# Performance work log

Measured on AMD Instinct MI355X. Metric: run time of the kernel, lower is better.

The kernel has to match this reference:

```python
import math
import jax, jax.numpy as jnp
from jax import lax

D_MODEL = 1024
BATCH = 16
SEQ = 2048
DEPTH = 1

GRID_W = 64
CTX_LEN = 256

N_HEADS = 8
N_KV_HEADS = 2
HEAD_DIM = 128
ATTN_DIM = N_HEADS * HEAD_DIM
KV_DIM = N_KV_HEADS * HEAD_DIM
Q_BLOCK = 128
ROPE_THETA = 10000.0
ROPE_AXIS_DIM = HEAD_DIM // 2

SSM_DIM = 512
SSM_GROUP = 16
N_SSM_GROUPS = SSM_DIM // SSM_GROUP
SSM_STATE = 64
N_DIRECTIONS = 2
DT_MIN = 1e-3
DT_MAX = 1e-1

N_BRANCHES = 2
Q_END = ATTN_DIM
K_END = Q_END + KV_DIM
V_END = K_END + KV_DIM
U_END = V_END + SSM_DIM
D_IN = U_END + N_BRANCHES * D_MODEL

D_FF = 2816
CONV_W = 3

N_MOD = 6
EPS = 1e-6


def _rmsnorm(x, w):
    xf = x.astype(jnp.float32)
    y = xf * lax.rsqrt(jnp.mean(xf * xf, axis=-1, keepdims=True) + EPS)
    return (y * w.astype(jnp.float32)).astype(x.dtype)


def _modulate(h, shift, scale):
    return h * (1.0 + scale) + shift


def _heads(t, n_heads):
    b, l, _ = t.shape
    return t.reshape(b, l, n_heads, HEAD_DIM).transpose(0, 2, 1, 3)


def _tokens(t):
    b, n, l, dh = t.shape
    return t.transpose(0, 2, 1, 3).reshape(b, l, n * dh)


def _rope_tables(rows, cols):
    inv_freq = ROPE_THETA ** (-jnp.arange(0, ROPE_AXIS_DIM, 2, dtype=jnp.float32) / ROPE_AXIS_DIM)
    ang = jnp.concatenate([rows[:, None] * inv_freq, cols[:, None] * inv_freq], axis=-1)
    return jnp.cos(ang), jnp.sin(ang)


def _apply_rope(t, cos, sin):
    tf = t.astype(jnp.float32).reshape(*t.shape[:-1], HEAD_DIM // 2, 2)
    t0, t1 = tf[..., 0], tf[..., 1]
    out = jnp.stack([t0 * cos - t1 * sin, t0 * sin + t1 * cos], axis=-1)
    return out.reshape(t.shape).astype(t.dtype)


def _gqa_sweep(q, k, v):
    b, h, lq, dh = q.shape
    rep = h // N_KV_HEADS
    nblk = lq // Q_BLOCK
    qb = jnp.moveaxis(q.reshape(b, N_KV_HEADS, rep, nblk, Q_BLOCK, dh), 3, 0)
    scale = 1.0 / math.sqrt(HEAD_DIM)

    def one_block(q_blk):
        s = jnp.einsum('bkgqd,bktd->bkgqt', q_blk, k).astype(jnp.float32) * scale
        p = jax.nn.softmax(s, axis=-1).astype(v.dtype)
        return jnp.einsum('bkgqt,bktd->bkgqd', p, v)

    o = lax.map(one_block, qb)
    return jnp.moveaxis(o, 0, 3).reshape(b, h, lq, dh)


def _zoh(lam_re, lam_im, log_dt, b_re, b_im):
    lam_re = lam_re.astype(jnp.float32)
    lam_im = lam_im.astype(jnp.float32)
    b_re = b_re.astype(jnp.float32)
    b_im = b_im.astype(jnp.float32)
    dt = jnp.exp(log_dt.astype(jnp.float32))[:, None]
    mag = jnp.exp(lam_re * dt)
    ang = lam_im * dt
    abar_re = mag * jnp.cos(ang)
    abar_im = mag * jnp.sin(ang)
    den = lam_re * lam_re + lam_im * lam_im
    nr = abar_re - 1.0
    ni = abar_im
    f_re = (nr * lam_re + ni * lam_im) / den
    f_im = (ni * lam_re - nr * lam_im) / den
    bbar_re = f_re[..., None] * b_re - f_im[..., None] * b_im
    bbar_im = f_re[..., None] * b_im + f_im[..., None] * b_re
    return abar_re, abar_im, bbar_re, bbar_im


def _ssm_combine(first, second):
    a_re, a_im, x_re, x_im = first
    b_re, b_im, y_re, y_im = second
    return (a_re * b_re - a_im * b_im,
            a_re * b_im + a_im * b_re,
            b_re * x_re - b_im * x_im + y_re,
            b_re * x_im + b_im * x_re + y_im)


def _s5_direction(u_ctx, u_lat, lam_re, lam_im, log_dt, b_re, b_im, reverse):
    abar_re, abar_im, bbar_re, bbar_im = _zoh(lam_re, lam_im, log_dt, b_re, b_im)

    def drive(u):
        return (jnp.einsum('blgp,gnp->blgn', u, bbar_re),
                jnp.einsum('blgp,gnp->blgn', u, bbar_im))

    def scan(bu_re, bu_im):
        l = bu_re.shape[1]
        a_re = jnp.broadcast_to(abar_re, (1, l) + abar_re.shape)
        a_im = jnp.broadcast_to(abar_im, (1, l) + abar_im.shape)
        _, _, s_re, s_im = lax.associative_scan(
            _ssm_combine, (a_re, a_im, bu_re, bu_im), reverse=reverse, axis=1)
        return s_re, s_im

    ctx_end = 0 if reverse else -1
    lat_start = -1 if reverse else 0
    sc_re, sc_im = scan(*drive(u_ctx))
    s0_re, s0_im = sc_re[:, ctx_end], sc_im[:, ctx_end]
    bl_re, bl_im = drive(u_lat)
    bl_re = bl_re.at[:, lat_start].add(abar_re * s0_re - abar_im * s0_im)
    bl_im = bl_im.at[:, lat_start].add(abar_re * s0_im + abar_im * s0_re)
    sl_re, sl_im = scan(bl_re, bl_im)
    return sl_re, sl_im, sc_re, sc_im


def _s5_readout(s_re, s_im, c_re, c_im):
    y = (jnp.einsum('blgn,gpn->blgp', s_re, c_re.astype(jnp.float32))
         - jnp.einsum('blgn,gpn->blgp', s_im, c_im.astype(jnp.float32)))
    return y.reshape(y.shape[0], y.shape[1], SSM_DIM)


def _s5_bidirectional(u_lat, u_ctx, lam_re, lam_im, log_dt, b_re, b_im, c_re, c_im, d_skip, with_ctx_out):
    b, l, _ = u_lat.shape
    lc = u_ctx.shape[1]
    ul = u_lat.astype(jnp.float32).reshape(b, l, N_SSM_GROUPS, SSM_GROUP)
    uc = u_ctx.astype(jnp.float32).reshape(b, lc, N_SSM_GROUPS, SSM_GROUP)
    d = d_skip.astype(jnp.float32)
    y_lat = u_lat.astype(jnp.float32) * d
    ctx_terms = [u_ctx.astype(jnp.float32) * d] if with_ctx_out else []
    for direction in range(N_DIRECTIONS):
        sl_re, sl_im, sc_re, sc_im = _s5_direction(
            uc, ul, lam_re[direction], lam_im[direction], log_dt[direction],
            b_re[direction], b_im[direction], reverse=(direction == 1))
        y_lat = y_lat + _s5_readout(sl_re, sl_im, c_re[direction], c_im[direction])
        if with_ctx_out:
            ctx_terms.append(_s5_readout(sc_re, sc_im, c_re[direction], c_im[direction]))
    y_ctx = sum(ctx_terms).astype(u_ctx.dtype) if with_ctx_out else None
    return y_lat.astype(u_lat.dtype), y_ctx


def _merge_branches(attn_tok, ssm_tok, g, w_attn_br, w_glu, w_out):
    p_attn = attn_tok @ w_attn_br
    glu_a, glu_b = jnp.split(jax.nn.gelu(ssm_tok) @ w_glu, 2, axis=-1)
    p_ssm = glu_a * jax.nn.sigmoid(glu_b)
    g_attn, g_ssm = jnp.split(g, N_BRANCHES, axis=-1)
    return (jax.nn.sigmoid(g_attn) * p_attn + jax.nn.sigmoid(g_ssm) * p_ssm) @ w_out


def _conv_ffn(h, w_up, conv_w, conv_b, w_down):
    z = h @ w_up
    l = z.shape[1]
    pad = CONV_W // 2
    zp = jnp.pad(z, ((0, 0), (pad, pad), (0, 0)))
    z = sum(zp[:, j:j + l] * conv_w[j] for j in range(CONV_W)) + conv_b
    val, gate = jnp.split(z, 2, axis=-1)
    return (jax.nn.silu(gate) * val) @ w_down


def setup_inputs(seed: int = 0) -> dict:
    key = jax.random.key(seed)
    ks = jax.random.split(key, 32)
    f32 = jnp.float32
    G, N, P = N_SSM_GROUPS, SSM_STATE, SSM_GROUP

    def nrm(k, shape, scale):
        return jax.random.normal(k, shape, f32) * scale

    n_idx = jnp.arange(N, dtype=f32)
    lam_re = -0.5 + nrm(ks[10], (DEPTH, N_DIRECTIONS, G, N), 0.01)
    lam_im = math.pi * n_idx + nrm(ks[11], (DEPTH, N_DIRECTIONS, G, N), 0.01)
    log_dt = jax.random.uniform(ks[12], (DEPTH, N_DIRECTIONS, G), f32,
                                math.log(DT_MIN), math.log(DT_MAX))
    return {
        'x': nrm(ks[0], (BATCH, SEQ, D_MODEL), 1.0),
        'c': nrm(ks[1], (BATCH, D_MODEL), 1.0),
        'ctx': nrm(ks[2], (BATCH, CTX_LEN, D_MODEL), 1.0),
        'c_ctx': nrm(ks[3], (D_MODEL,), 1.0),
        'w_mod': nrm(ks[4], (DEPTH, D_MODEL, N_MOD * D_MODEL), 0.5 * D_MODEL ** -0.5),
        'b_mod': nrm(ks[5], (DEPTH, N_MOD * D_MODEL), 0.02),
        'norm1_w': 1.0 + nrm(ks[6], (DEPTH, D_MODEL), 0.02),
        'norm2_w': 1.0 + nrm(ks[7], (DEPTH, D_MODEL), 0.02),
        'w_in': nrm(ks[8], (DEPTH, D_MODEL, D_IN), D_MODEL ** -0.5),
        'q_norm_w': 1.0 + nrm(ks[9], (DEPTH, HEAD_DIM), 0.02),
        'k_norm_w': 1.0 + nrm(ks[13], (DEPTH, HEAD_DIM), 0.02),
        'w_attn_br': nrm(ks[14], (DEPTH, ATTN_DIM, D_MODEL), ATTN_DIM ** -0.5),
        'ssm_lambda_re': lam_re,
        'ssm_lambda_im': lam_im,
        'ssm_log_dt': log_dt,
        'ssm_b_re': nrm(ks[15], (DEPTH, N_DIRECTIONS, G, N, P), (2 * P) ** -0.5),
        'ssm_b_im': nrm(ks[16], (DEPTH, N_DIRECTIONS, G, N, P), (2 * P) ** -0.5),
        'ssm_c_re': nrm(ks[17], (DEPTH, N_DIRECTIONS, G, P, N), (2 * N) ** -0.5),
        'ssm_c_im': nrm(ks[18], (DEPTH, N_DIRECTIONS, G, P, N), (2 * N) ** -0.5),
        'ssm_d': nrm(ks[19], (DEPTH, SSM_DIM), 1.0),
        'w_glu': nrm(ks[20], (DEPTH, SSM_DIM, 2 * D_MODEL), SSM_DIM ** -0.5),
        'w_out': nrm(ks[21], (DEPTH, D_MODEL, D_MODEL), D_MODEL ** -0.5),
        'w_up': nrm(ks[22], (DEPTH, D_MODEL, 2 * D_FF), D_MODEL ** -0.5),
        'conv_w': nrm(ks[23], (DEPTH, CONV_W, 2 * D_FF), CONV_W ** -0.5),
        'conv_b': nrm(ks[24], (DEPTH, 2 * D_FF), 0.02),
        'w_down': nrm(ks[25], (DEPTH, D_FF, D_MODEL), D_FF ** -0.5),
        'final_norm_w': 1.0 + nrm(ks[26], (D_MODEL,), 0.02),
    }


def reference(x, c, ctx, c_ctx, w_mod, b_mod, norm1_w, norm2_w, w_in, q_norm_w, k_norm_w,
              w_attn_br, ssm_lambda_re, ssm_lambda_im, ssm_log_dt, ssm_b_re, ssm_b_im,
              ssm_c_re, ssm_c_im, ssm_d, w_glu, w_out, w_up, conv_w, conv_b, w_down,
              final_norm_w):
    l = x.shape[1]
    ROWS = l // GRID_W
    rows = jnp.repeat(jnp.arange(ROWS, dtype=jnp.float32), GRID_W)
    cols = jnp.tile(jnp.arange(GRID_W, dtype=jnp.float32), ROWS)
    cos, sin = _rope_tables(rows, cols)

    for layer in range(DEPTH):
        update_ctx = layer < DEPTH - 1
        mod = jax.nn.silu(c) @ w_mod[layer] + b_mod[layer]
        mod_c = jax.nn.silu(c_ctx) @ w_mod[layer] + b_mod[layer]
        sh1, sc1, g1, sh2, sc2, g2 = jnp.split(mod[:, None, :], N_MOD, axis=-1)
        csh1, csc1, cg1, csh2, csc2, cg2 = jnp.split(mod_c, N_MOD, axis=-1)
        w_in_l = w_in[layer]

        h = _modulate(_rmsnorm(x, norm1_w[layer]), sh1, sc1)
        hc = _modulate(_rmsnorm(ctx, norm1_w[layer]), csh1, csc1)
        q, k, v, u, g = jnp.split(h @ w_in_l, (Q_END, K_END, V_END, U_END), axis=-1)
        kc, vc, uc = jnp.split(hc @ w_in_l[:, Q_END:U_END], (KV_DIM, 2 * KV_DIM), axis=-1)

        q = _apply_rope(_rmsnorm(_heads(q, N_HEADS), q_norm_w[layer]), cos, sin)
        k = _apply_rope(_rmsnorm(_heads(k, N_KV_HEADS), k_norm_w[layer]), cos, sin)
        v = _heads(v, N_KV_HEADS)
        kc = _rmsnorm(_heads(kc, N_KV_HEADS), k_norm_w[layer])
        vc = _heads(vc, N_KV_HEADS)
        attn_tok = _tokens(_gqa_sweep(q, jnp.concatenate([kc, k], axis=2),
                                      jnp.concatenate([vc, v], axis=2)))

        y_ssm, y_ssm_c = _s5_bidirectional(
            u, uc, ssm_lambda_re[layer], ssm_lambda_im[layer], ssm_log_dt[layer],
            ssm_b_re[layer], ssm_b_im[layer], ssm_c_re[layer], ssm_c_im[layer], ssm_d[layer],
            with_ctx_out=update_ctx)

        x_mix = _merge_branches(attn_tok, y_ssm, g, w_attn_br[layer], w_glu[layer], w_out[layer])
        x = x + g1 * x_mix

        h2 = _modulate(_rmsnorm(x, norm2_w[layer]), sh2, sc2)
# ... rest of the reference not shown
```

## Files before the change

kernel.hip:

```cpp
#include <hip/hip_runtime.h>
#include <cstdio>
#include <cstdint>

typedef unsigned short bf16_t;
typedef short bf16x8 __attribute__((ext_vector_type(8)));
typedef short s16x4 __attribute__((ext_vector_type(4)));
typedef float f32x4 __attribute__((ext_vector_type(4)));
typedef float f32x16 __attribute__((ext_vector_type(16)));
typedef unsigned u32x4 __attribute__((ext_vector_type(4)));
typedef unsigned u32x2 __attribute__((ext_vector_type(2)));
typedef float f32x2 __attribute__((ext_vector_type(2)));

constexpr int NB = 16, SEQ = 2048, DM = 1024, LC = 256, LKV = LC + SEQ;
constexpr int ML = NB * SEQ, MC = NB * LC, MT = ML + MC;
constexpr int DIN = 4096, DFF = 2816, NUP = 2 * DFF;
constexpr int NG = 32, NS = 64, PG = 16;
constexpr int TCH = 32, NCH = SEQ / TCH, KCAT = TCH * PG + 256;
constexpr int UROWS = 1280;
constexpr float EPS = 1e-6f;

constexpr size_t MiB = 1u << 20;
constexpr size_t WS_CTL = 0, WS_MOD = 1 * MiB;
constexpr size_t WS_WIN = 16 * MiB, WS_WBR = 24 * MiB, WS_WGLU = 26 * MiB, WS_WOUT = 28 * MiB, WS_WUP = 30 * MiB, WS_WDN = 41 * MiB;
constexpr size_t WS_H = 48 * MiB;
constexpr size_t WS_Q = 120 * MiB;
constexpr size_t WS_K = 184 * MiB;
constexpr size_t WS_V = 202 * MiB;
constexpr size_t WS_UCAT = 220 * MiB;
constexpr size_t WS_SG = 280 * MiB;
constexpr size_t WS_O = 408 * MiB;
constexpr size_t WS_SSM = 472 * MiB;
constexpr size_t WS_A32 = 2 * MiB;
constexpr size_t OUT_W1 = 0, OUT_B3 = 8 * MiB, OUT_L = 32 * MiB;
constexpr size_t WS_YTMP = 48 * MiB;
constexpr size_t WS_GLU = 48 * MiB;
constexpr size_t WS_MG = 184 * MiB;
constexpr size_t WS_H2 = 48 * MiB;
constexpr size_t WS_A = 112 * MiB;
constexpr size_t WS_HALO = 288 * MiB;
constexpr size_t WS_XS = 300 * MiB;
constexpr size_t WS_XS2 = 301 * MiB;
constexpr size_t WS_NEED = 512 * MiB;

__device__ __forceinline__ int opaque_tid(int wave) { int t = wave * 64 + (int)__builtin_amdgcn_mbcnt_hi(~0u, __builtin_amdgcn_mbcnt_lo(~0u, 0u)); asm volatile("" : "+v"(t)); return t; }
__device__ __forceinline__ float bf2f(bf16_t v) { return __uint_as_float(((unsigned)v) << 16); }
__device__ __forceinline__ bf16_t f2bf(float f) { unsigned u = __float_as_uint(f); u += 0x7fffu + ((u >> 16) & 1u); return (bf16_t)(u >> 16); }
__device__ __forceinline__ float sigmoidf_(float x) { return 1.f / (1.f + __expf(-x)); }
__device__ __forceinline__ float siluf_(float x) { return x / (1.f + __expf(-x)); }
__device__ __forceinline__ float gelu_tanh(float x) { const float u = 0.7978845608028654f * (x + 0.044715f * x * x * x); return x / (1.f + __expf(-2.f * u)); }
__device__ __forceinline__ float wave_sum(float v) {
#pragma unroll
    for (int o = 1; o < 64; o <<= 1) v += __shfl_xor(v, o);
    return v;
}
__device__ __forceinline__ size_t ucat_idx(int b, int t, int ch) { const int g = ch >> 4, q = ch & 15, c = t >> 5, j = t & 31; return ((size_t)(g * UROWS + b * NCH + c)) * KCAT + j * PG + q; }
__device__ __forceinline__ size_t ucat_ctx_idx(int b, int tc, int ch) { const int g = ch >> 4, q = ch & 15, c = tc >> 5, j = tc & 31; return ((size_t)(g * UROWS + 1024 + b * 8 + c)) * KCAT + j * PG + q; }

__device__ __forceinline__ void qk_norm_rope_row(bf16_t* p, const float* __restrict__ w, int pos, int lane) {
    const unsigned raw = *(const unsigned*)(p + 2 * lane);
    const float v0 = bf2f((bf16_t)(raw & 0xffff)), v1 = bf2f((bf16_t)(raw >> 16));
    const float rs = rsqrtf(wave_sum(v0 * v0 + v1 * v1) * (1.f / 128.f) + EPS);
    float y0 = v0 * rs * w[2 * lane], y1 = v1 * rs * w[2 * lane + 1];
    if (pos >= 0) {
        const float coord = (lane < 32) ? (float)(pos >> 6) : (float)(pos & 63);
        const float invf = exp2f(-(float)(2 * (lane & 31)) * (13.287712379549449f / 64.f));
        const float ang = coord * invf; const float cs = cosf(ang), sn = sinf(ang);
        const float o0 = y0 * cs - y1 * sn, o1 = y0 * sn + y1 * cs; y0 = o0; y1 = o1;
    }
    *(unsigned*)(p + 2 * lane) = (unsigned)f2bf(y0) | ((unsigned)f2bf(y1) << 16);
}
namespace att {
constexpr int D = 128, NW = 8, QBLK = 32, KVBLK = 64;
constexpr float SCALE = 0.088388347648318440f;
constexpr float THR = 8.f;
constexpr int LDQ = 1024, LDK = 256, LDO = 1024;
constexpr size_t SHM_V = KVBLK * D * 2, SHM_K = KVBLK * D * 2, SHM_ATTN = 2 * SHM_V + 2 * SHM_K + NW * 64 * 4;
#define KSWZ(row, colB) ((row) * 256 + ((colB) ^ (((row) & 7) << 4)))
#define SBAR() __builtin_amdgcn_sched_barrier(0)
__device__ __forceinline__ int crow(int r, int hi) { return (r & 3) + 8 * (r >> 2) + 4 * hi; }
__device__ __forceinline__ unsigned cvtpk(float lo, float hi) { unsigned r; asm volatile("v_cvt_pk_bf16_f32 %0, %1, %2" : "=v"(r) : "v"(lo), "v"(hi)); return r; }
__device__ __forceinline__ void partialSM(f32x16& p0, f32x16& p1, float& m_reg, float& mn, float& alpha) {
    constexpr float C = SCALE * 1.4426950408889634f;
    float pmax = p0[0]; for (int r = 1; r < 16; ++r) pmax = fmaxf(pmax, p0[r]); for (int r = 0; r < 16; ++r) pmax = fmaxf(pmax, p1[r]);
    { auto rr = __builtin_amdgcn_permlane32_swap(__float_as_uint(pmax), __float_as_uint(pmax), false, false);
      pmax = fmaxf(__uint_as_float(rr[0]), __uint_as_float(rr[1])); }
    if (__builtin_expect(__all(pmax - m_reg <= THR / SCALE), 1)) { mn = m_reg; alpha = 1.f; }
    else { mn = fmaxf(m_reg, pmax); alpha = __builtin_amdgcn_exp2f((m_reg - mn) * C); m_reg = mn; }
    float mnC = -mn * C;
    for (int r = 0; r < 16; ++r) p0[r] = fmaf(p0[r], C, mnC); for (int r = 0; r < 16; ++r) p1[r] = fmaf(p1[r], C, mnC);
    for (int r = 0; r < 16; ++r) p0[r] = __builtin_amdgcn_exp2f(p0[r]);
}
__device__ __forceinline__ void finishSM(f32x16& p0, f32x16& p1, float alpha, float& l_reg, bf16x8& pa0, bf16x8& pa1, bf16x8& pa2, bf16x8& pa3) {
    for (int r = 0; r < 16; ++r) p1[r] = __builtin_amdgcn_exp2f(p1[r]);
    float ps = 0; for (int r = 0; r < 16; ++r) ps += p0[r]; for (int r = 0; r < 16; ++r) ps += p1[r];
    { auto rr = __builtin_amdgcn_permlane32_swap(__float_as_uint(ps), __float_as_uint(ps), false, false);
      ps = __uint_as_float(rr[0]) + __uint_as_float(rr[1]); }
    l_reg = l_reg * alpha + ps;
// ... 22 lines not shown
    const s16x4 l0 = tr_read<v_rd_off(D0, 0, 0)>(vb), h0 = tr_read<v_rd_off(D0, 0, 1)>(vb), l1 = tr_read<v_rd_off(D0, 1, 0)>(vb), h1 = tr_read<v_rd_off(D0, 1, 1)>(vb);
    const s16x4 l2 = tr_read<v_rd_off(D0, 2, 0)>(vb), h2 = tr_read<v_rd_off(D0, 2, 1)>(vb), l3 = tr_read<v_rd_off(D0, 3, 0)>(vb), h3 = tr_read<v_rd_off(D0, 3, 1)>(vb);
    asm volatile("s_waitcnt lgkmcnt(0)" ::: "memory"); SBAR();
#define PK(L, H) (bf16x8){L[0], L[1], L[2], L[3], H[0], H[1], H[2], H[3]}
    od = __builtin_amdgcn_mfma_f32_32x32x16_bf16(pa0, PK(l0, h0), od, 0, 0, 0);
    od = __builtin_amdgcn_mfma_f32_32x32x16_bf16(pa1, PK(l1, h1), od, 0, 0, 0);
    od = __builtin_amdgcn_mfma_f32_32x32x16_bf16(pa2, PK(l2, h2), od, 0, 0, 0);
    od = __builtin_amdgcn_mfma_f32_32x32x16_bf16(pa3, PK(l3, h3), od, 0, 0, 0);
#undef PK
}
__device__ __forceinline__ void pv_d0(f32x16* o, int vb, bf16x8 pa0, bf16x8 pa1, bf16x8 pa2, bf16x8 pa3) {
    pv_one<0>(o[0], vb, pa0, pa1, pa2, pa3); pv_one<1>(o[1], vb, pa0, pa1, pa2, pa3); pv_one<2>(o[2], vb, pa0, pa1, pa2, pa3); pv_one<3>(o[3], vb, pa0, pa1, pa2, pa3);
}
__device__ __forceinline__ void attn_dense_body(const bf16_t* __restrict__ Qb, const bf16_t* __restrict__ Kh, const bf16_t* __restrict__ Vh, bf16_t* __restrict__ Ob, int seq, char* lds, int wave_id) {
    const int tid = opaque_tid(wave_id), wid = tid >> 6, lane = tid & 63, r32 = lane & 31, hi = lane >> 5;
    bf16_t* V_lds = (bf16_t*)lds; bf16_t* K_lds = (bf16_t*)(lds + 2 * SHM_V);
    float* ws = (float*)(lds + 2 * SHM_V + 2 * SHM_K) + wid * 64; float* li_l = ws; float* al_l = ws + 32;
    float m_reg = -1e30f, l_reg = 0; f32x16 o[4] = {}; bf16x8 qr[8];
    const bf16_t* Qw = Qb + (long)(wid * QBLK + r32) * LDQ + hi * 8;
#pragma unroll
    for (int d0 = 0; d0 < 8; ++d0) qr[d0] = *reinterpret_cast<const bf16x8*>(Qw + d0 * 16);
    const int sr = tid >> 4, sc = (tid & 15) * 8, vst0 = v_st(sr, sc), vst1 = v_st(32 + sr, sc);
    const int vb0 = (int)(uintptr_t)V_lds + v_rd_base(lane);
    struct { bf16x8 vs0, vs1, ks0, ks1; } sr_[2];
#define SLOAD(i, k0) do { sr_[i].vs0 = *reinterpret_cast<const bf16x8*>(&Vh[(long)((k0) + sr) * LDK + sc]); sr_[i].vs1 = *reinterpret_cast<const bf16x8*>(&Vh[(long)((k0) + 32 + sr) * LDK + sc]); \
    sr_[i].ks0 = *reinterpret_cast<const bf16x8*>(&Kh[(long)((k0) + sr) * LDK + sc]); sr_[i].ks1 = *reinterpret_cast<const bf16x8*>(&Kh[(long)((k0) + 32 + sr) * LDK + sc]); } while (0)
#define SWRITE(b, i) do { *(bf16x8*)((char*)V_lds + (b) * SHM_V + vst0) = sr_[i].vs0;          \
    *(bf16x8*)((char*)V_lds + (b) * SHM_V + vst1) = sr_[i].vs1; int kc = sc * 2;               \
    *(bf16x8*)((char*)K_lds + (b) * SHM_K + KSWZ(sr, kc)) = sr_[i].ks0;                       \
    *(bf16x8*)((char*)K_lds + (b) * SHM_K + KSWZ(32 + sr, kc)) = sr_[i].ks1; } while (0)
#define SWAIT() asm volatile("s_waitcnt vmcnt(4)" ::: "memory")
#define RESC(a) do { if (__any((a) < 1.f)) { if (hi == 0) al_l[r32] = (a); asm volatile("s_waitcnt lgkmcnt(0)" ::: "memory"); \
    for (int d = 0; d < 4; ++d) for (int r = 0; r < 16; ++r) o[d][r] *= al_l[crow(r, hi)]; } } while (0)
    f32x16 pA0, pA1, pB0, pB1; float mnA, mnB, alA, alB; bf16x8 pa0, pa1, pa2, pa3; const int NT = seq / KVBLK;
    constexpr int SE = 0, SO = 1;
    SLOAD(SE, 0); asm volatile("s_waitcnt vmcnt(0)" ::: "memory"); SWRITE(0, SE); __syncthreads();
    qkt(pA0, pA1, K_lds, qr, r32, hi); partialSM(pA0, pA1, m_reg, mnA, alA);
    SLOAD(SO, KVBLK); if (2 < NT) SLOAD(SE, 2 * KVBLK);
    SWAIT(); SWRITE(1, SO); __syncthreads();
    for (int j = 1; j + 1 < NT; j += 2) {
        SBAR(); qkt(pB0, pB1, (bf16_t*)((char*)K_lds + SHM_K), qr, r32, hi);
        finishSM(pA0, pA1, alA, l_reg, pa0, pa1, pa2, pa3); SBAR();
        SLOAD(SO, (j + 2) * KVBLK); SBAR();
        pv_d0(o, vb0, pa0, pa1, pa2, pa3); partialSM(pB0, pB1, m_reg, mnB, alB);
        __syncthreads(); SWAIT(); SWRITE(0, SE);
        RESC(alB); __syncthreads();
        SBAR(); qkt(pA0, pA1, K_lds, qr, r32, hi);
        finishSM(pB0, pB1, alB, l_reg, pa0, pa1, pa2, pa3); SBAR();
        if (j + 3 < NT) SLOAD(SE, (j + 3) * KVBLK); SBAR();
        pv_d0(o, vb0 + (int)SHM_V, pa0, pa1, pa2, pa3); partialSM(pA0, pA1, m_reg, mnA, alA);
        __syncthreads(); SWAIT(); SWRITE(1, SO);
        RESC(alA); __syncthreads();
    }
    SBAR(); qkt(pB0, pB1, (bf16_t*)((char*)K_lds + SHM_K), qr, r32, hi);
    finishSM(pA0, pA1, alA, l_reg, pa0, pa1, pa2, pa3); SBAR();
    pv_d0(o, vb0, pa0, pa1, pa2, pa3); partialSM(pB0, pB1, m_reg, mnB, alB);
    __syncthreads(); RESC(alB);
    finishSM(pB0, pB1, alB, l_reg, pa0, pa1, pa2, pa3); SBAR();
    pv_d0(o, vb0 + (int)SHM_V, pa0, pa1, pa2, pa3);
    { const int tid2 = opaque_tid(wave_id), lane2 = tid2 & 63, r32b = lane2 & 31, hib = lane2 >> 5;
      float* li2 = (float*)(lds + 2 * SHM_V + 2 * SHM_K) + wave_id * 64;
      if (hib == 0) li2[r32b] = l_reg; asm volatile("s_waitcnt lgkmcnt(0)" ::: "memory");
      float rli[16];
#pragma unroll
      for (int r = 0; r < 16; ++r) rli[r] = __builtin_amdgcn_rcpf(li2[crow(r, hib)]);
      bf16_t* Ow = Ob + (long)(wave_id * QBLK) * LDO;
#pragma unroll
      for (int r = 0; r < 16; ++r) { int orow = crow(r, hib);
          for (int d0 = 0; d0 < 4; ++d0) Ow[(long)orow * LDO + d0 * 32 + r32b] = f2bf(o[d0][r] * rli[r]); } }
    __syncthreads();
#undef SLOAD
#undef SWRITE
// ... 42 lines not shown

#include <hip/hip_cooperative_groups.h>
namespace cg = cooperative_groups;
#define LAS __attribute__((address_space(3)))
#define GAS __attribute__((address_space(1)))

namespace pg8 {
constexpr int BM = 256, BK = 64, HALF = 128, HTB = HALF * BK * 2, STAGE_BYTES = 8 * HTB, NXCD = 8, WGM = 8;
__host__ __device__ __forceinline__ int lds_byte(int r, int c) { const int st = (r >> 4) * 2 + (c >> 5), rr = r & 15, cc = c & 31, ob = rr * 64 + cc * 2; return st * 1024 + (ob ^ (((ob >> 9) & 1) << 5)); }
__host__ __device__ __forceinline__ void stage_rc(int b, int& R, int& C) { const int st = b / 1024, sb = b % 1024, swz = sb ^ (((sb >> 9) & 1) << 5); R = (st >> 1) * 16 + swz / 64; C = (st & 1) * 32 + (swz % 64) / 2; }
__host__ __device__ __forceinline__ int perm32(int rho) { const int n = rho >> 4, i = rho & 15; return 8 * (i >> 2) + 4 * n + (i & 3); }
struct Unit { int pm, pn, grp; };
struct Gemm { const bf16_t* A; const bf16_t* Bt; int lda, ldb, K; size_t a_grp, b_grp; int amode; };
struct StaticOrder {
    int nM, nN, nwg, G, c;
    __device__ __forceinline__ void init(int nM_, int nN_, int G_, int c_) { nM = nM_; nN = nN_; nwg = nM * nN; G = G_; c = c_; }
    __device__ __forceinline__ bool next(int i, Unit& u) const {
        const long L = (long)i * G + c; if (L >= nwg) return false;
        int wgid = (int)L; { const int q = nwg / NXCD, r = nwg % NXCD, xcd = wgid % NXCD, off = wgid / NXCD; wgid = (xcd < r ? xcd * (q + 1) : r * (q + 1) + (xcd - r) * q) + off; }
        const int nig = WGM * nN, gid = wgid / nig, fm = gid * WGM, gsz = (nM - fm) < WGM ? (nM - fm) : WGM;
        u.pm = fm + ((wgid % nig) % gsz); u.pn = (wgid % nig) / gsz; u.grp = 0; return true;
    }
};
__device__ __forceinline__ unsigned cvt_pk_bf16(float lo, float hi) { unsigned r; asm volatile("v_cvt_pk_bf16_f32 %0, %1, %2" : "=v"(r) : "v"(lo), "v"(hi)); return r; }
#define EPI_ROWS_BF16(ROWPTR, BJSTRIDE, XF) do { \
    _Pragma("unroll") for (int ai = 0; ai < 2; ++ai) _Pragma("unroll") for (int m = 0; m < 4; ++m) { const int row = row0 + ai * HALF + m * 16; bf16_t* rp = (ROWPTR); \
        _Pragma("unroll") for (int bj = 0; bj < 2; ++bj) { f32x4 v0 = acc[ai][bj][m][0], v1 = acc[ai][bj][m][1]; \
            _Pragma("unroll") for (int j = 0; j < 4; ++j) { v0[j] = XF(v0[j]); v1[j] = XF(v1[j]); } \
            u32x4 w; w.x = cvt_pk_bf16(v0[0], v0[1]); w.y = cvt_pk_bf16(v0[2], v0[3]); w.z = cvt_pk_bf16(v1[0], v1[1]); w.w = cvt_pk_bf16(v1[2], v1[3]); \
            *(u32x4*)(rp + (size_t)bj * (BJSTRIDE)) = w; } } } while (0)
template <class Epi, class Sched, bool ALIGN_EPI = true, bool SP2 = true>
__device__ __forceinline__ void gemm_phase(LAS unsigned char* lds, const Gemm g, const Sched& S, const Epi& E, int wave_id) {
    const int tid = opaque_tid(wave_id), wid = __builtin_amdgcn_readfirstlane(tid >> 6), lane = tid & 63, wr = wid >> 2, wc = wid & 3, fr = lane & 15, fq = lane >> 4;
    const int K = g.K, nt = K / BK;
    unsigned voffA[2], voffB[2];
#pragma unroll
    for (int i = 0; i < 2; ++i) { int R, C; stage_rc(tid * 16 + i * 8192, R, C); const int Rb = Epi::PERM ? ((R & ~31) + perm32(R & 31)) : R;
        voffA[i] = g.amode == 1 ? (unsigned)((((C >> 4) * 1024 + (R >> 5)) * 512 + (R & 31) * 16 + (C & 15)) * 2) : (unsigned)(R * g.lda + C) * 2u; voffB[i] = (unsigned)(Rb * g.ldb + C) * 2u; }
    const size_t kstep = (size_t)(BK * 2), kstepA = g.amode == 1 ? (size_t)4 * 1024 * 512 * 2 : kstep;
    const size_t hstepA = g.amode == 1 ? (size_t)4 * 512 * 2 : (size_t)HALF * g.lda * 2, hstepB = (size_t)HALF * g.ldb * 2;
    const size_t tstepA = 2 * hstepA, tstepB = 2 * hstepB;
    const unsigned ldsw = (unsigned)wid * 1024u;
    const int aoff = lds_byte(wr * 64 + fr, fq * 8), boff = lds_byte(wc * 32 + fr, fq * 8);
#define PG8_SA(b, h) (((b) * 2 + (h)) * HTB)
#define PG8_SB(b, h) ((4 + (b) * 2 + (h)) * HTB)
#define PG8_STAGE(bufoff, gbase, voff) do { _Pragma("unroll") for (int _i = 0; _i < 2; ++_i) \
        __builtin_amdgcn_global_load_lds((const unsigned*)((const char*)(gbase) + (voff)[_i]), (LAS unsigned*)(lds + (bufoff) + ldsw + _i * 8192), 16, 0, 0); } while (0)
#define PG8_LDA(dst, b, h) do { _Pragma("unroll") for (int m = 0; m < 4; ++m) _Pragma("unroll") for (int k = 0; k < 2; ++k) dst[m][k] = *(const LAS bf16x8*)(lds + PG8_SA(b, h) + aoff + m * 2048 + k * 1024); } while (0)
#define PG8_LDB(dst, b, h) do { _Pragma("unroll") for (int n = 0; n < 2; ++n) _Pragma("unroll") for (int k = 0; k < 2; ++k) dst[n][k] = *(const LAS bf16x8*)(lds + PG8_SB(b, h) + boff + n * 2048 + k * 1024); } while (0)
#define PG8_MMA(ai, bj, At, Bt) do { __builtin_amdgcn_s_setprio(1); _Pragma("unroll") for (int m = 0; m < 4; ++m) _Pragma("unroll") for (int n = 0; n < 2; ++n) _Pragma("unroll") for (int k = 0; k < 2; ++k) \
        acc[ai][bj][m][n] = __builtin_amdgcn_mfma_f32_16x16x32_bf16(Bt[n][k], At[m][k], acc[ai][bj][m][n], 0, 0, 0); __builtin_amdgcn_s_setprio(0); } while (0)
#define PG8_WAIT_V(n) asm volatile("s_waitcnt vmcnt(" #n ")" ::: "memory")
#define PG8_WAIT_L(n) asm volatile("s_waitcnt lgkmcnt(" #n ")" ::: "memory")
#define PG8_BAR __builtin_amdgcn_s_barrier()
#define PG8_SCHED __builtin_amdgcn_sched_barrier(0)
    Unit cur, nxt; int ui = 0;
    if (!S.next(0, cur)) return;
    f32x4 acc[2][2][4][2];
#pragma unroll
    for (int a = 0; a < 2; ++a)
#pragma unroll
// ... 143 lines not shown
            asm volatile("s_waitcnt vmcnt(0)" ::: "memory");
        }
    }
    __syncthreads();
}

constexpr int MK_LDS = 147456;
constexpr int NWV = 8;
#ifndef MK_HI
#define MK_HI 16
#endif
#ifndef S5_NAIVE
#define S5_NAIVE 0
#endif
#ifndef USE_XBAR
#define USE_XBAR 1
#endif
#ifndef REPMASK
#define REPMASK 0x0
#endif
#define REPS(k) for (int rep_ = 0; rep_ <= ((REPMASK >> (k)) & 1); ++rep_)
struct MkArgs { const float* in[27]; float* out; unsigned char* ws; int ph_lo, ph_hi; };

__device__ __forceinline__ unsigned pk2(float lo, float hi) { return (unsigned)f2bf(lo) | ((unsigned)f2bf(hi) << 16); }
template <int MAP> __device__ __forceinline__ void transpose_item(const float* __restrict__ W, int K, int N, bf16_t* __restrict__ WT, LAS float* scr, int item, int lane) {
    const int nblk = N / 32, kb = item / nblk, nb = item % nblk, k0 = 64 * kb, n0 = 32 * nb;
#pragma unroll 8
    for (int i = 0; i < 32; ++i) { const int kk = 2 * i + (lane >> 5); scr[kk * 33 + (lane & 31)] = W[(size_t)(k0 + kk) * N + n0 + (lane & 31)]; }
    asm volatile("s_waitcnt lgkmcnt(0)" ::: "memory");
    const int c = lane & 7;
#pragma unroll
    for (int j = 0; j < 4; ++j) { const int n = (lane >> 3) + 8 * j; const LAS float* s = scr + (8 * c) * 33 + n;
        u32x4 o; o.x = pk2(s[0 * 33], s[1 * 33]); o.y = pk2(s[2 * 33], s[3 * 33]); o.z = pk2(s[4 * 33], s[5 * 33]); o.w = pk2(s[6 * 33], s[7 * 33]);
        int dr = n0 + n; if (MAP == 1) { const int cc = dr >= DFF ? dr - DFF : dr; dr = (cc >> 7) * 256 + (dr >= DFF ? 128 : 0) + (cc & 127); }
        if (MAP == 2) { const int cc = dr & 1023; dr = (cc >> 7) * 256 + (dr >= 1024 ? 128 : 0) + (cc & 127); }
        *(u32x4*)(WT + (size_t)dr * K + k0 + 8 * c) = o; }
    asm volatile("s_waitcnt lgkmcnt(0)" ::: "memory");
}
__device__ __forceinline__ void norm_mod_rows4(const float* __restrict__ src, const float* __restrict__ w, const float* __restrict__ sh, const float* __restrict__ sc, bf16_t* __restrict__ dst, int lane) {
    f32x4 v[4][4]; float ss[4];
#pragma unroll
    for (int r = 0; r < 4; ++r)
#pragma unroll
        for (int j = 0; j < 4; ++j) v[r][j] = *(const f32x4*)(src + (size_t)r * DM + j * 256 + lane * 4);
#pragma unroll
    for (int r = 0; r < 4; ++r) { float s = 0.f;
#pragma unroll
// ... 116 lines not shown
};
struct EpiResidFast {
    static constexpr bool PERM = false; const float* base; float* out; const float* gate;
    EPI_NOPRE
    __device__ __forceinline__ void operator()(const f32x4 (&acc)[2][2][4][2], const pg8::Unit& u, int wr, int wc, int fr, int fq, const Pre& pre_) const {
        using namespace pg8; const int row0 = u.pm * BM + wr * 64 + fr, col0 = u.pn * BM + wc * 32 + 4 * fq;
        const float* gp = gate + (size_t)((u.pm * BM) / SEQ) * 6144 + col0;
        f32x4 gv[2][2];
#pragma unroll
        for (int bj = 0; bj < 2; ++bj)
#pragma unroll
            for (int n = 0; n < 2; ++n) gv[bj][n] = *(const f32x4*)(gp + bj * HALF + n * 16);
#pragma unroll
        for (int ai = 0; ai < 2; ++ai)
#pragma unroll
            for (int m = 0; m < 4; ++m) { const size_t off = (size_t)(row0 + ai * HALF + m * 16) * 1024 + col0;
#pragma unroll
                for (int bj = 0; bj < 2; ++bj)
#pragma unroll
                    for (int n = 0; n < 2; ++n) { const f32x4 bs = *(const f32x4*)(base + off + bj * HALF + n * 16); *(f32x4*)(out + off + bj * HALF + n * 16) = bs + gv[bj][n] * acc[ai][bj][m][n]; }
                asm volatile("" ::: "memory"); }
    }
};
template <int CTRL> __device__ __forceinline__ float dppf(float x) { return __builtin_bit_cast(float, __builtin_amdgcn_update_dpp(0, __builtin_bit_cast(int, x), CTRL, 0xf, 0xf, false)); }
struct EpiUpConv {
    static constexpr bool PERM = true;
    struct Pre { f32x2 v; };
    __device__ __forceinline__ Pre pre(const pg8::Unit& u, int p, int lane) const { const int c = u.pn * 128 + lane * 2;
        const float* sp = p < 3 ? cw + p * NUP + c : p == 3 ? cb + c : p < 7 ? cw + (p - 4) * NUP + DFF + c : cb + DFF + c; Pre r; r.v = *(const f32x2*)sp; return r; }
    bf16_t* A; float* HALO; const float* cw; const float* cb; LAS float* Bd; LAS float* Pm;
    __device__ __forceinline__ void operator()(const f32x4 (&acc)[2][2][4][2], const pg8::Unit& u, int wr, int wc, int fr, int fq, const Pre& pre_) const {
        using namespace pg8;
        const int x0 = wc * 32 + 8 * fq;
        if (fr == 0) {
#pragma unroll
            for (int ai = 0; ai < 2; ++ai)
#pragma unroll
                for (int bj = 0; bj < 2; ++bj)
#pragma unroll
                    for (int n = 0; n < 2; ++n) *(LAS f32x4*)(Bd + (ai * 4 + wr * 2) * 256 + bj * 128 + x0 + 4 * n) = acc[ai][bj][0][n]; }
        if (fr == 15) {
#pragma unroll
            for (int ai = 0; ai < 2; ++ai)
#pragma unroll
                for (int bj = 0; bj < 2; ++bj)
#pragma unroll
                    for (int n = 0; n < 2; ++n) *(LAS f32x4*)(Bd + (ai * 4 + wr * 2 + 1) * 256 + bj * 128 + x0 + 4 * n) = acc[ai][bj][3][n]; }
        {
          const int p = wr * 4 + wc, xx = (fq * 16 + fr) * 2; Pm[p * 128 + xx] = pre_.v.x; Pm[p * 128 + xx + 1] = pre_.v.y; }
        asm volatile("s_waitcnt lgkmcnt(0)" ::: "memory"); __builtin_amdgcn_s_barrier(); asm volatile("" ::: "memory");
        const int cbase = u.pn * 128 + x0;
        float* hz = HALO + ((size_t)(u.pm * 22 + u.pn) * 4) * 256;
#pragma unroll
        for (int ai = 0; ai < 2; ++ai) {
            const int blk = 2 * ai + wr;
            const LAS float* pbp = Bd + (((blk - 1) >> 1) * 4 + ((blk - 1) & 1) * 2 + 1) * 256 + x0;
            const LAS float* nbp = Bd + (((blk + 1) >> 1) * 4 + ((blk + 1) & 1) * 2) * 256 + x0;
#pragma unroll
            for (int n = 0; n < 2; ++n) {
                const int c = cbase + 4 * n;
                const LAS float* pp = Pm + x0 + 4 * n;
                float o[4][4];
#pragma unroll
                for (int j = 0; j < 4; ++j) {
                    const float w0v = pp[j], w1v = pp[128 + j], w2v = pp[256 + j], bv = pp[384 + j], w0g = pp[512 + j], w1g = pp[640 + j], w2g = pp[768 + j], bg = pp[896 + j];
                    float pbv = 0.f, pbg = 0.f, nbv = 0.f, nbg = 0.f;
                    if (blk > 0) { pbv = pbp[4 * n + j]; pbg = pbp[128 + 4 * n + j]; }
                    if (blk < 3) { nbv = nbp[4 * n + j]; nbg = nbp[128 + 4 * n + j]; }
                    float zv[4], zg[4], rv[4], rg[4], lv[4], lg[4];
#pragma unroll
                    for (int m = 0; m < 4; ++m) { zv[m] = acc[ai][0][m][n][j]; zg[m] = acc[ai][1][m][n][j]; rv[m] = dppf<0x121>(zv[m]); rg[m] = dppf<0x121>(zg[m]); lv[m] = dppf<0x12F>(zv[m]); lg[m] = dppf<0x12F>(zg[m]); }
#pragma unroll
                    for (int m = 0; m < 4; ++m) {
                        const float pv = fr > 0 ? rv[m] : (m > 0 ? rv[m > 0 ? m - 1 : 0] : pbv), pg = fr > 0 ? rg[m] : (m > 0 ? rg[m > 0 ? m - 1 : 0] : pbg);
                        const float nv = fr < 15 ? lv[m] : (m < 3 ? lv[m < 3 ? m + 1 : 3] : nbv), ng = fr < 15 ? lg[m] : (m < 3 ? lg[m < 3 ? m + 1 : 3] : nbg);
                        const float cv = w0v * pv + w1v * zv[m] + w2v * nv + bv, cg = w0g * pg + w1g * zg[m] + w2g * ng + bg;
                        if (m == 0 && blk == 0 && fr == 0) { hz[0 * 256 + x0 + 4 * n + j] = zv[0]; hz[0 * 256 + 128 + x0 + 4 * n + j] = zg[0]; hz[2 * 256 + x0 + 4 * n + j] = cv; hz[2 * 256 + 128 + x0 + 4 * n + j] = cg; }
                        if (m == 3 && blk == 3 && fr == 15) { hz[1 * 256 + x0 + 4 * n + j] = zv[3]; hz[1 * 256 + 128 + x0 + 4 * n + j] = zg[3]; hz[3 * 256 + x0 + 4 * n + j] = cv; hz[3 * 256 + 128 + x0 + 4 * n + j] = cg; }
                        o[m][j] = siluf_(cg) * cv; }
                }
#pragma unroll
                for (int m = 0; m < 4; ++m) { const int row = u.pm * BM + ai * HALF + wr * 64 + m * 16 + fr; u32x2 w; w.x = cvt_pk_bf16(o[m][0], o[m][1]); w.y = cvt_pk_bf16(o[m][2], o[m][3]);
                    *(u32x2*)(A + (size_t)row * DFF + c) = w; }
                asm volatile("" ::: "memory");
            }
        }
    }
};
__device__ __forceinline__ void conv_fix_panel(int pm, const float* __restrict__ HALO, const float* __restrict__ cw, bf16_t* __restrict__ A, int tid) {
#pragma unroll
    for (int rk = 0; rk < 2; ++rk) {
        if (rk == 0 ? (pm & 7) == 0 : (pm & 7) == 7) continue;
        const int nb = rk == 0 ? pm - 1 : pm + 1;
        for (int c = tid; c < DFF; c += NWV * 64) { const int pn = c >> 7, x = c & 127;
            const float* hp = HALO + ((size_t)(pm * 22 + pn) * 4 + 2 + rk) * 256; const float* hn = HALO + ((size_t)(nb * 22 + pn) * 4 + (rk == 0 ? 1 : 0)) * 256;
            const float wv = cw[(rk == 0 ? 0 : 2) * NUP + c], wg = cw[(rk == 0 ? 0 : 2) * NUP + DFF + c];
            const float val = hp[x] + wv * hn[x], gate = hp[128 + x] + wg * hn[128 + x];
            A[(size_t)(pm * 256 + (rk == 0 ? 0 : 255)) * DFF + c] = f2bf(siluf_(gate) * val); }
    }
}
__device__ __forceinline__ int sidx(int d, int ri, int n) { return d * 128 + ri * 64 + n; }
__device__ __forceinline__ void s5_tables_block(const S5In& P, int g, int qr, bf16_t* __restrict__ W1, bf16_t* __restrict__ B3, float* __restrict__ A32, LAS unsigned char* lds, int tid) {
    LAS float* BBs = (LAS float*)lds;
    LAS float* PWs = BBs + 4096;
    LAS float* CCs = PWs + 66 * 130;
// ... 292 lines not shown
#pragma unroll
                for (int i = 0; i < 8; ++i) { const float t0 = ar * sr - ai * si + lr[i], t1 = ar * si + ai * sr + li[i]; sr = t0; si = t1; } }
#pragma unroll 1
              for (int i0 = 0; i0 < 64; i0 += 32) { float lr[32], li[32];
#pragma unroll
                  for (int i = 0; i < 32; ++i) { const int row = b * 64 + (d == 0 ? i0 + i : 63 - i0 - i); lr[i] = Lg[(size_t)row * 256]; li[i] = Lg[(size_t)row * 256 + 64]; }
#pragma unroll
                  for (int i = 0; i < 32; ++i) { const int row = b * 64 + (d == 0 ? i0 + i : 63 - i0 - i);
                      Sg[(size_t)row * KCAT] = f2bf(sr); Sg[(size_t)row * KCAT + 64] = f2bf(si);
                      const float t0 = ar * sr - ai * si + lr[i], t1 = ar * si + ai * sr + li[i]; sr = t0; si = t1; } }
              asm volatile("s_waitcnt vmcnt(0)" ::: "memory"); __syncthreads(); }
            pg8::Gemm gm{Ucat, (const bf16_t*)((char*)a.out + OUT_B3), KCAT, KCAT, KCAT, (size_t)UROWS * KCAT * 2, (size_t)512 * KCAT * 2, 0}; OrderOne S{{pm, pn, g}}; EpiS3 E{SSM};
            REPS(20) pg8::gemm_phase<EpiS3, OrderOne>(lds, gm, S, E, wave);
        }
#endif
    }
    SEAM(5);
    if (IN(6)) REPS(6) { pg8::Gemm g{SSM, WTglu, 512, 512, 512, 0, 0, 1}; OrderRect S; S.so.init(ML / 256, 2048 / 256, G, bx); EpiGluPair E{SG, GLU}; pg8::gemm_phase<EpiGluPair, OrderRect>(lds, g, S, E, wave); }
    SEAM(6);
    if (IN(7)) REPS(7) { pg8::Gemm g{O, WTbr, DM, DM, DM, 0, 0, 0}; OrderRect S; S.so.init(ML / 256, DM / 256, G, bx); EpiMergeFast E{SG, GLU, MG}; pg8::gemm_phase<EpiMergeFast, OrderRect>(lds, g, S, E, wave); }
    SEAM(7);
    if (IN(8)) REPS(8) { pg8::Gemm g{MG, WTout, DM, DM, DM, 0, 0, 0}; OrderRect S; S.so.init(ML / 256, DM / 256, G, bx); EpiResNorm<1> E{a.in[0], out, mod + 2048, a.in[7], (unsigned*)(ws + WS_XS2), (unsigned*)(ws + WS_CTL + 65536), (LAS float*)(lds + 131072), H2, mod + 3072, mod + 4096}; pg8::gemm_phase<EpiResNorm<1>, OrderRect>(lds, g, S, E, wave); }
    SEAM(8);
    if (IN(10)) REPS(10) { pg8::Gemm g{H2, WTup, DM, DM, DM, 0, 0, 0}; OrderRect S; S.so.init(ML / 256, NUP / 256, G, bx);
        EpiUpConv E{Ab, (float*)(ws + WS_HALO), a.in[23], a.in[24], (LAS float*)(lds + 131072), (LAS float*)(lds + 131072 + 8192)}; pg8::gemm_phase<EpiUpConv, OrderRect>(lds, g, S, E, wave); }
    SEAM(10);
    if (IN(14)) { PHASE_IDS; pg8::Gemm g{Ab, WTdn, DFF, DFF, DFF, 0, 0, 0}; OrderRect S; S.so.init(ML / 256, DM / 256, G, bx);
        { pg8::Unit u; for (int i = 0; S.next(i, u); ++i) conv_fix_panel(u.pm, (const float*)(ws + WS_HALO), a.in[23], Ab, tid); asm volatile("s_waitcnt vmcnt(0)" ::: "memory"); __syncthreads(); }
        EpiResNorm<0> E{out, out, mod + 5120, a.in[26], (unsigned*)(ws + WS_XS), (unsigned*)(ws + WS_CTL + 16384), (LAS float*)(lds + 131072), nullptr, nullptr, nullptr}; pg8::gemm_phase<EpiResNorm<0>, OrderRect>(lds, g, S, E, wave); }
#undef IN
#undef SEAM
#undef mod
#undef WTin
#undef WTbr
#undef WTglu
#undef WTout
#undef WTup
#undef WTdn
#undef H
#undef Q
#undef Kb
#undef Vb
#undef Ucat
#undef Uctx
#undef SG
#undef O
#undef SSM
// ... 28 lines not shown
```

Baseline: 1.761 ms.

## Permute up-projection A rows for in-lane conv, use native bf16 converts, reduce attention staging depth

The up-projection GEMM now loads A rows in a permuted order (amode 2). Each lane then holds four consecutive sequence rows, so the width-3 depthwise conv mostly reads neighbours from its own registers and needs only two DPP moves per boundary instead of four DPP shuffles per element. The bf16 conversion and sigmoid/silu helpers switch to compiler-native vector conversion and hardware reciprocal, which may change rounding slightly. Attention's register staging depth defaults to one buffer instead of two. That lowers register pressure but waits for all outstanding loads before each LDS write, which may expose more latency.

```diff
diff --git a/kernel.hip b/kernel.hip
--- a/kernel.hip
+++ b/kernel.hip
@@ -44,10 +44,12 @@
 
 __device__ __forceinline__ int opaque_tid(int wave) { int t = wave * 64 + (int)__builtin_amdgcn_mbcnt_hi(~0u, __builtin_amdgcn_mbcnt_lo(~0u, 0u)); asm volatile("" : "+v"(t)); return t; }
 __device__ __forceinline__ float bf2f(bf16_t v) { return __uint_as_float(((unsigned)v) << 16); }
-__device__ __forceinline__ bf16_t f2bf(float f) { unsigned u = __float_as_uint(f); u += 0x7fffu + ((u >> 16) & 1u); return (bf16_t)(u >> 16); }
-__device__ __forceinline__ float sigmoidf_(float x) { return 1.f / (1.f + __expf(-x)); }
-__device__ __forceinline__ float siluf_(float x) { return x / (1.f + __expf(-x)); }
-__device__ __forceinline__ float gelu_tanh(float x) { const float u = 0.7978845608028654f * (x + 0.044715f * x * x * x); return x / (1.f + __expf(-2.f * u)); }
+typedef __bf16 bf16v2_t __attribute__((ext_vector_type(2)));
+__device__ __forceinline__ unsigned pk2(float lo, float hi) { const f32x2 v = {lo, hi}; return __builtin_bit_cast(unsigned, __builtin_convertvector(v, bf16v2_t)); }
+__device__ __forceinline__ bf16_t f2bf(float f) { return (bf16_t)(pk2(f, f) & 0xffffu); }
+__device__ __forceinline__ float sigmoidf_(float x) { return __builtin_amdgcn_rcpf(1.f + __expf(-x)); }
+__device__ __forceinline__ float siluf_(float x) { return x * __builtin_amdgcn_rcpf(1.f + __expf(-x)); }
+__device__ __forceinline__ float gelu_tanh(float x) { const float u = 0.7978845608028654f * (x + 0.044715f * x * x * x); return x * __builtin_amdgcn_rcpf(1.f + __expf(-2.f * u)); }
 __device__ __forceinline__ float wave_sum(float v) {
 #pragma unroll
     for (int o = 1; o < 64; o <<= 1) v += __shfl_xor(v, o);
@@ -73,6 +75,9 @@
 constexpr int D = 128, NW = 8, QBLK = 32, KVBLK = 64;
 constexpr float SCALE = 0.088388347648318440f;
 constexpr float THR = 8.f;
+#ifndef ATT_SDEPTH
+#define ATT_SDEPTH 1
+#endif
 constexpr int LDQ = 1024, LDK = 256, LDO = 1024;
 constexpr size_t SHM_V = KVBLK * D * 2, SHM_K = KVBLK * D * 2, SHM_ATTN = 2 * SHM_V + 2 * SHM_K + NW * 64 * 4;
 #define KSWZ(row, colB) ((row) * 256 + ((colB) ^ (((row) & 7) << 4)))
@@ -141,32 +146,33 @@
     for (int d0 = 0; d0 < 8; ++d0) qr[d0] = *reinterpret_cast<const bf16x8*>(Qw + d0 * 16);
     const int sr = tid >> 4, sc = (tid & 15) * 8, vst0 = v_st(sr, sc), vst1 = v_st(32 + sr, sc);
     const int vb0 = (int)(uintptr_t)V_lds + v_rd_base(lane);
-    struct { bf16x8 vs0, vs1, ks0, ks1; } sr_[2];
+    constexpr int SDEPTH = ATT_SDEPTH;
+    struct { bf16x8 vs0, vs1, ks0, ks1; } sr_[SDEPTH];
 #define SLOAD(i, k0) do { sr_[i].vs0 = *reinterpret_cast<const bf16x8*>(&Vh[(long)((k0) + sr) * LDK + sc]); sr_[i].vs1 = *reinterpret_cast<const bf16x8*>(&Vh[(long)((k0) + 32 + sr) * LDK + sc]); \
     sr_[i].ks0 = *reinterpret_cast<const bf16x8*>(&Kh[(long)((k0) + sr) * LDK + sc]); sr_[i].ks1 = *reinterpret_cast<const bf16x8*>(&Kh[(long)((k0) + 32 + sr) * LDK + sc]); } while (0)
 #define SWRITE(b, i) do { *(bf16x8*)((char*)V_lds + (b) * SHM_V + vst0) = sr_[i].vs0;          \
     *(bf16x8*)((char*)V_lds + (b) * SHM_V + vst1) = sr_[i].vs1; int kc = sc * 2;               \
     *(bf16x8*)((char*)K_lds + (b) * SHM_K + KSWZ(sr, kc)) = sr_[i].ks0;                       \
     *(bf16x8*)((char*)K_lds + (b) * SHM_K + KSWZ(32 + sr, kc)) = sr_[i].ks1; } while (0)
-#define SWAIT() asm volatile("s_waitcnt vmcnt(4)" ::: "memory")
+#define SWAIT() do { if constexpr (SDEPTH == 2) asm volatile("s_waitcnt vmcnt(4)" ::: "memory"); else asm volatile("s_waitcnt vmcnt(0)" ::: "memory"); } while (0)
 #define RESC(a) do { if (__any((a) < 1.f)) { if (hi == 0) al_l[r32] = (a); asm volatile("s_waitcnt lgkmcnt(0)" ::: "memory"); \
     for (int d = 0; d < 4; ++d) for (int r = 0; r < 16; ++r) o[d][r] *= al_l[crow(r, hi)]; } } while (0)
     f32x16 pA0, pA1, pB0, pB1; float mnA, mnB, alA, alB; bf16x8 pa0, pa1, pa2, pa3; const int NT = seq / KVBLK;
-    constexpr int SE = 0, SO = 1;
+    constexpr int SE = 0, SO = SDEPTH - 1;
     SLOAD(SE, 0); asm volatile("s_waitcnt vmcnt(0)" ::: "memory"); SWRITE(0, SE); __syncthreads();
     qkt(pA0, pA1, K_lds, qr, r32, hi); partialSM(pA0, pA1, m_reg, mnA, alA);
-    SLOAD(SO, KVBLK); if (2 < NT) SLOAD(SE, 2 * KVBLK);
+    SLOAD(SO, KVBLK); if constexpr (SDEPTH == 2) { if (2 < NT) SLOAD(SE, 2 * KVBLK); }
     SWAIT(); SWRITE(1, SO); __syncthreads();
     for (int j = 1; j + 1 < NT; j += 2) {
         SBAR(); qkt(pB0, pB1, (bf16_t*)((char*)K_lds + SHM_K), qr, r32, hi);
         finishSM(pA0, pA1, alA, l_reg, pa0, pa1, pa2, pa3); SBAR();
-        SLOAD(SO, (j + 2) * KVBLK); SBAR();
+        SLOAD(SO, (j + SDEPTH) * KVBLK); SBAR();
         pv_d0(o, vb0, pa0, pa1, pa2, pa3); partialSM(pB0, pB1, m_reg, mnB, alB);
         __syncthreads(); SWAIT(); SWRITE(0, SE);
         RESC(alB); __syncthreads();
         SBAR(); qkt(pA0, pA1, K_lds, qr, r32, hi);
         finishSM(pB0, pB1, alB, l_reg, pa0, pa1, pa2, pa3); SBAR();
-        if (j + 3 < NT) SLOAD(SE, (j + 3) * KVBLK); SBAR();
+        if (SDEPTH == 1 || j + 3 < NT) SLOAD(SE, (j + 1 + SDEPTH) * KVBLK); SBAR();
         pv_d0(o, vb0 + (int)SHM_V, pa0, pa1, pa2, pa3); partialSM(pA0, pA1, m_reg, mnA, alA);
         __syncthreads(); SWAIT(); SWRITE(1, SO);
         RESC(alA); __syncthreads();
@@ -255,7 +261,7 @@
         u.pm = fm + ((wgid % nig) % gsz); u.pn = (wgid % nig) / gsz; u.grp = 0; return true;
     }
 };
-__device__ __forceinline__ unsigned cvt_pk_bf16(float lo, float hi) { unsigned r; asm volatile("v_cvt_pk_bf16_f32 %0, %1, %2" : "=v"(r) : "v"(lo), "v"(hi)); return r; }
+__device__ __forceinline__ unsigned cvt_pk_bf16(float lo, float hi) { return pk2(lo, hi); }
 #define EPI_ROWS_BF16(ROWPTR, BJSTRIDE, XF) do { \
     _Pragma("unroll") for (int ai = 0; ai < 2; ++ai) _Pragma("unroll") for (int m = 0; m < 4; ++m) { const int row = row0 + ai * HALF + m * 16; bf16_t* rp = (ROWPTR); \
         _Pragma("unroll") for (int bj = 0; bj < 2; ++bj) { f32x4 v0 = acc[ai][bj][m][0], v1 = acc[ai][bj][m][1]; \
@@ -269,7 +275,7 @@
     unsigned voffA[2], voffB[2];
 #pragma unroll
     for (int i = 0; i < 2; ++i) { int R, C; stage_rc(tid * 16 + i * 8192, R, C); const int Rb = Epi::PERM ? ((R & ~31) + perm32(R & 31)) : R;
-        voffA[i] = g.amode == 1 ? (unsigned)((((C >> 4) * 1024 + (R >> 5)) * 512 + (R & 31) * 16 + (C & 15)) * 2) : (unsigned)(R * g.lda + C) * 2u; voffB[i] = (unsigned)(Rb * g.ldb + C) * 2u; }
+        voffA[i] = g.amode == 1 ? (unsigned)((((C >> 4) * 1024 + (R >> 5)) * 512 + (R & 31) * 16 + (C & 15)) * 2) : g.amode == 2 ? (unsigned)((((R & ~63) | (4 * (R & 15) + ((R >> 4) & 3))) * g.lda + C) * 2) : (unsigned)(R * g.lda + C) * 2u; voffB[i] = (unsigned)(Rb * g.ldb + C) * 2u; }
     const size_t kstep = (size_t)(BK * 2), kstepA = g.amode == 1 ? (size_t)4 * 1024 * 512 * 2 : kstep;
     const size_t hstepA = g.amode == 1 ? (size_t)4 * 512 * 2 : (size_t)HALF * g.lda * 2, hstepB = (size_t)HALF * g.ldb * 2;
     const size_t tstepA = 2 * hstepA, tstepB = 2 * hstepB;
@@ -459,7 +465,6 @@
 #define REPS(k) for (int rep_ = 0; rep_ <= ((REPMASK >> (k)) & 1); ++rep_)
 struct MkArgs { const float* in[27]; float* out; unsigned char* ws; int ph_lo, ph_hi; };
 
-__device__ __forceinline__ unsigned pk2(float lo, float hi) { return (unsigned)f2bf(lo) | ((unsigned)f2bf(hi) << 16); }
 template <int MAP> __device__ __forceinline__ void transpose_item(const float* __restrict__ W, int K, int N, bf16_t* __restrict__ WT, LAS float* scr, int item, int lane) {
     const int nblk = N / 32, kb = item / nblk, nb = item % nblk, k0 = 64 * kb, n0 = 32 * nb;
 #pragma unroll 8
@@ -622,7 +627,8 @@
                 asm volatile("" ::: "memory"); }
     }
 };
-template <int CTRL> __device__ __forceinline__ float dppf(float x) { return __builtin_bit_cast(float, __builtin_amdgcn_update_dpp(0, __builtin_bit_cast(int, x), CTRL, 0xf, 0xf, false)); }
+template <int CTRL> __device__ __forceinline__ float dppf(float x) { return __builtin_bit_cast(float, __builtin_amdgcn_mov_dpp(__builtin_bit_cast(int, x), CTRL, 0xf, 0xf, true)); }
+template <int CTRL> __device__ __forceinline__ float dpp_old(float old, float x) { return __builtin_bit_cast(float, __builtin_amdgcn_update_dpp(__builtin_bit_cast(int, old), __builtin_bit_cast(int, x), CTRL, 0xf, 0xf, false)); }
 struct EpiUpConv {
     static constexpr bool PERM = true;
     struct Pre { f32x2 v; };
@@ -667,20 +673,20 @@
                     float pbv = 0.f, pbg = 0.f, nbv = 0.f, nbg = 0.f;
                     if (blk > 0) { pbv = pbp[4 * n + j]; pbg = pbp[128 + 4 * n + j]; }
                     if (blk < 3) { nbv = nbp[4 * n + j]; nbg = nbp[128 + 4 * n + j]; }
-                    float zv[4], zg[4], rv[4], rg[4], lv[4], lg[4];
-#pragma unroll
-                    for (int m = 0; m < 4; ++m) { zv[m] = acc[ai][0][m][n][j]; zg[m] = acc[ai][1][m][n][j]; rv[m] = dppf<0x121>(zv[m]); rg[m] = dppf<0x121>(zg[m]); lv[m] = dppf<0x12F>(zv[m]); lg[m] = dppf<0x12F>(zg[m]); }
+                    float zv[4], zg[4];
+#pragma unroll
+                    for (int m = 0; m < 4; ++m) { zv[m] = acc[ai][0][m][n][j]; zg[m] = acc[ai][1][m][n][j]; }
+                    const float pv0 = dpp_old<0x111>(pbv, zv[3]), pg0 = dpp_old<0x111>(pbg, zg[3]), nv3 = dpp_old<0x101>(nbv, zv[0]), ng3 = dpp_old<0x101>(nbg, zg[0]);
 #pragma unroll
                     for (int m = 0; m < 4; ++m) {
-                        const float pv = fr > 0 ? rv[m] : (m > 0 ? rv[m > 0 ? m - 1 : 0] : pbv), pg = fr > 0 ? rg[m] : (m > 0 ? rg[m > 0 ? m - 1 : 0] : pbg);
-                        const float nv = fr < 15 ? lv[m] : (m < 3 ? lv[m < 3 ? m + 1 : 3] : nbv), ng = fr < 15 ? lg[m] : (m < 3 ? lg[m < 3 ? m + 1 : 3] : nbg);
-                        const float cv = w0v * pv + w1v * zv[m] + w2v * nv + bv, cg = w0g * pg + w1g * zg[m] + w2g * ng + bg;
+                        const float pv = m == 0 ? pv0 : zv[m > 0 ? m - 1 : 0], pg = m == 0 ? pg0 : zg[m > 0 ? m - 1 : 0], nv = m == 3 ? nv3 : zv[m < 3 ? m + 1 : 3], ng = m == 3 ? ng3 : zg[m < 3 ? m + 1 : 3];
+                        const float cv = fmaf(w0v, pv, fmaf(w1v, zv[m], fmaf(w2v, nv, bv))), cg = fmaf(w0g, pg, fmaf(w1g, zg[m], fmaf(w2g, ng, bg)));
                         if (m == 0 && blk == 0 && fr == 0) { hz[0 * 256 + x0 + 4 * n + j] = zv[0]; hz[0 * 256 + 128 + x0 + 4 * n + j] = zg[0]; hz[2 * 256 + x0 + 4 * n + j] = cv; hz[2 * 256 + 128 + x0 + 4 * n + j] = cg; }
                         if (m == 3 && blk == 3 && fr == 15) { hz[1 * 256 + x0 + 4 * n + j] = zv[3]; hz[1 * 256 + 128 + x0 + 4 * n + j] = zg[3]; hz[3 * 256 + x0 + 4 * n + j] = cv; hz[3 * 256 + 128 + x0 + 4 * n + j] = cg; }
                         o[m][j] = siluf_(cg) * cv; }
                 }
 #pragma unroll
-                for (int m = 0; m < 4; ++m) { const int row = u.pm * BM + ai * HALF + wr * 64 + m * 16 + fr; u32x2 w; w.x = cvt_pk_bf16(o[m][0], o[m][1]); w.y = cvt_pk_bf16(o[m][2], o[m][3]);
+                for (int m = 0; m < 4; ++m) { const int row = u.pm * BM + ai * HALF + wr * 64 + 4 * fr + m; u32x2 w; w.x = cvt_pk_bf16(o[m][0], o[m][1]); w.y = cvt_pk_bf16(o[m][2], o[m][3]);
                     *(u32x2*)(A + (size_t)row * DFF + c) = w; }
                 asm volatile("" ::: "memory");
             }
@@ -1019,7 +1025,7 @@
     SEAM(7);
     if (IN(8)) REPS(8) { pg8::Gemm g{MG, WTout, DM, DM, DM, 0, 0, 0}; OrderRect S; S.so.init(ML / 256, DM / 256, G, bx); EpiResNorm<1> E{a.in[0], out, mod + 2048, a.in[7], (unsigned*)(ws + WS_XS2), (unsigned*)(ws + WS_CTL + 65536), (LAS float*)(lds + 131072), H2, mod + 3072, mod + 4096}; pg8::gemm_phase<EpiResNorm<1>, OrderRect>(lds, g, S, E, wave); }
     SEAM(8);
-    if (IN(10)) REPS(10) { pg8::Gemm g{H2, WTup, DM, DM, DM, 0, 0, 0}; OrderRect S; S.so.init(ML / 256, NUP / 256, G, bx);
+    if (IN(10)) REPS(10) { pg8::Gemm g{H2, WTup, DM, DM, DM, 0, 0, 2}; OrderRect S; S.so.init(ML / 256, NUP / 256, G, bx);
         EpiUpConv E{Ab, (float*)(ws + WS_HALO), a.in[23], a.in[24], (LAS float*)(lds + 131072), (LAS float*)(lds + 131072 + 8192)}; pg8::gemm_phase<EpiUpConv, OrderRect>(lds, g, S, E, wave); }
     SEAM(10);
     if (IN(14)) { PHASE_IDS; pg8::Gemm g{Ab, WTdn, DFF, DFF, DFF, 0, 0, 0}; OrderRect S; S.so.init(ML / 256, DM / 256, G, bx);
```

New measurement: 1.666 ms. 5.4% less time.
